# Kernel tuning notes

Hardware: AMD Instinct MI355X
Metric: run time of the kernel (lower is better)

The kernel has to match this reference:

```python
"""Interleaved hybrid streaming-encoder trunk (4 layers).

Layer i uses token mixer (i mod 2): even layers a chunk-causal gMLP spatial
gating unit, odd layers chunked band attention with a learned clipped
relative-position bias. Each layer is pre-RMSNorm + residual, followed by a
pre-RMSNorm SwiGLU FFN + residual. A final RMSNorm closes the trunk.

Inputs:  x (BATCH, SEQ, D_MODEL) float32 plus per-layer parameters.
Output:  (BATCH, SEQ, D_MODEL) float32.
"""
import jax, jax.numpy as jnp
from jax import lax

D_MODEL = 1024
BATCH = 2
SEQ = 8192
DEPTH = 4

CHUNK = 64
N_MIXERS = 2
EPS = 1e-6

SGU_BLOCK = 128
GMLP_HIDDEN = 2 * D_MODEL
SGU_GROUPS = 8
SGU_GROUP_DIM = GMLP_HIDDEN // SGU_GROUPS

N_HEADS = 16
HEAD_DIM = D_MODEL // N_HEADS
LEFT_CHUNKS = 8
BAND = (LEFT_CHUNKS + 1) * CHUNK
REL_MIN = -(CHUNK - 1)
REL_MAX = 128
N_REL = REL_MAX - REL_MIN + 1

D_FF = -(-(8 * D_MODEL) // (3 * 256)) * 256

N_A = (DEPTH + 1) // 2
N_B = DEPTH // 2


def rms_norm(x, g):
    xf = x.astype(jnp.float32)
    y = xf * lax.rsqrt(jnp.mean(xf * xf, axis=-1, keepdims=True) + EPS)
    return (y * g.astype(jnp.float32)).astype(x.dtype)


def gmlp_mixer(h, w_in, v_gain, w_s, b_s, w_out):
    """u * (W_s v + b) with W_s per channel group, block-causal at CHUNK granularity."""
    bsz, seq, _ = h.shape
    uv = jax.nn.gelu(h @ w_in)
    u, v = jnp.split(uv, 2, axis=-1)
    v = rms_norm(v, v_gain)
    nb = seq // SGU_BLOCK
    v = v.reshape(bsz, nb, SGU_BLOCK, SGU_GROUPS, SGU_GROUP_DIM)
    pos = jnp.arange(SGU_BLOCK)
    mask = (pos[None, :] // CHUNK) <= (pos[:, None] // CHUNK)
    w = w_s * mask.astype(w_s.dtype)[None]
    v = jnp.einsum('gpq,bnqgc->bnpgc', w, v) + b_s.T[None, None, :, :, None]
    y = u * v.reshape(bsz, seq, GMLP_HIDDEN)
    return y @ w_out


def chunk_attention(h, w_qkv, rel_bias, w_out):
    """Each CHUNK of queries attends to its own chunk and LEFT_CHUNKS previous chunks."""
    bsz, seq, _ = h.shape
    nc = seq // CHUNK
    qkv = (h @ w_qkv).reshape(bsz, seq, 3, N_HEADS, HEAD_DIM)
    q, k, v = qkv[:, :, 0], qkv[:, :, 1], qkv[:, :, 2]
    pad = LEFT_CHUNKS * CHUNK
    kp = jnp.pad(k, ((0, 0), (pad, 0), (0, 0), (0, 0)))
    vp = jnp.pad(v, ((0, 0), (pad, 0), (0, 0), (0, 0)))
    qi = jnp.arange(CHUNK)[:, None]
    kj = jnp.arange(BAND)[None, :]
    rel_idx = jnp.clip(qi - (kj - pad), REL_MIN, REL_MAX) - REL_MIN
    bias = rel_bias[:, rel_idx].astype(jnp.float32)
    scale = HEAD_DIM ** -0.5

    def one_chunk(c):
        start = c * CHUNK
        qc = lax.dynamic_slice_in_dim(q, start, CHUNK, axis=1)
        kc = lax.dynamic_slice_in_dim(kp, start, BAND, axis=1)
        vc = lax.dynamic_slice_in_dim(vp, start, BAND, axis=1)
        s = jnp.einsum('bqhd,bkhd->bhqk', qc, kc).astype(jnp.float32) * scale + bias
        valid = kj >= pad - start
        s = jnp.where(valid[None, None], s, -jnp.inf)
        p = jax.nn.softmax(s, axis=-1).astype(vc.dtype)
        return jnp.einsum('bhqk,bkhd->bqhd', p, vc)

    o = lax.map(one_chunk, jnp.arange(nc))
    o = jnp.moveaxis(o, 0, 1).reshape(bsz, seq, N_HEADS * HEAD_DIM)
    return o @ w_out


def swiglu(h, w_gate, w_up, w_down):
    return (jax.nn.silu(h @ w_gate) * (h @ w_up)) @ w_down


def setup_inputs(seed: int = 0) -> dict:
    key = jax.random.key(seed)
    ks = jax.random.split(key, 16)
    f32 = jnp.float32

    def nrm(k, shape, scale):
        return jax.random.normal(k, shape, f32) * scale

    return {
        "x": jax.random.normal(ks[0], (BATCH, SEQ, D_MODEL), f32),
        "norm_mix_g": 1.0 + nrm(ks[1], (DEPTH, D_MODEL), 0.05),
        "norm_ffn_g": 1.0 + nrm(ks[2], (DEPTH, D_MODEL), 0.05),
        "final_g": 1.0 + nrm(ks[3], (D_MODEL,), 0.05),
        "a_w_in": nrm(ks[4], (N_A, D_MODEL, 2 * GMLP_HIDDEN), D_MODEL ** -0.5),
        "a_v_gain": 1.0 + nrm(ks[5], (N_A, GMLP_HIDDEN), 0.05),
        "a_w_s": nrm(ks[6], (N_A, SGU_GROUPS, SGU_BLOCK, SGU_BLOCK), 0.5 * SGU_BLOCK ** -0.5),
        "a_b_s": 1.0 + nrm(ks[7], (N_A, SGU_GROUPS, SGU_BLOCK), 0.1),
        "a_w_out": nrm(ks[8], (N_A, GMLP_HIDDEN, D_MODEL), GMLP_HIDDEN ** -0.5),
        "b_w_qkv": nrm(ks[9], (N_B, D_MODEL, 3 * N_HEADS * HEAD_DIM), D_MODEL ** -0.5),
        "b_rel_bias": nrm(ks[10], (N_B, N_HEADS, N_REL), 0.5),
        "b_w_out": nrm(ks[11], (N_B, N_HEADS * HEAD_DIM, D_MODEL), (N_HEADS * HEAD_DIM) ** -0.5),
        "ffn_w_gate": nrm(ks[12], (DEPTH, D_MODEL, D_FF), D_MODEL ** -0.5),
        "ffn_w_up": nrm(ks[13], (DEPTH, D_MODEL, D_FF), D_MODEL ** -0.5),
        "ffn_w_down": nrm(ks[14], (DEPTH, D_FF, D_MODEL), D_FF ** -0.5),
    }


def reference(x, norm_mix_g, norm_ffn_g, final_g, a_w_in, a_v_gain, a_w_s, a_b_s,
              a_w_out, b_w_qkv, b_rel_bias, b_w_out, ffn_w_gate, ffn_w_up, ffn_w_down):
    for i in range(DEPTH):
        j = i // N_MIXERS
        hn = rms_norm(x, norm_mix_g[i])
        if i % N_MIXERS == 0:
            x = x + gmlp_mixer(hn, a_w_in[j], a_v_gain[j], a_w_s[j], a_b_s[j], a_w_out[j])
        else:
            x = x + chunk_attention(hn, b_w_qkv[j], b_rel_bias[j], b_w_out[j])
        hn = rms_norm(x, norm_ffn_g[i])
        x = x + swiglu(hn, ffn_w_gate[i], ffn_w_up[i], ffn_w_down[i])
    return rms_norm(x, final_g)
```

## Files before the change

kernel.hip:

```cpp
#include <hip/hip_runtime.h>
#include <cstdio>
#include <cstdint>
#ifndef PROBE
#define PROBE 0
#endif
namespace pg8 {
#define PG8_LAS __attribute__((address_space(3)))
typedef unsigned short bf16_t;
typedef short bf16x8 __attribute__((ext_vector_type(8)));
typedef float f32x4 __attribute__((ext_vector_type(4)));
typedef unsigned u32x4 __attribute__((ext_vector_type(4)));
constexpr int BM = 256, BK = 64, HALF = 128, HTB = HALF * BK * 2  , STAGE_BYTES = 8 * HTB, NXCD = 8, WGM = 8;

__host__ __device__ __forceinline__ int lds_byte(int r, int c) { const int st = (r >> 4) * 2 + (c >> 5), rr = r & 15, cc = c & 31, ob = rr * 64 + cc * 2; return st * 1024 + (ob ^ (((ob >> 9) & 1) << 5)); }
__host__ __device__ __forceinline__ void stage_rc(int b, int& R, int& C) { const int st = b / 1024, sb = b % 1024, swz = sb ^ (((sb >> 9) & 1) << 5); R = (st >> 1) * 16 + swz / 64; C = (st & 1) * 32 + (swz % 64) / 2; }
__host__ __device__ __forceinline__ int perm32(int rho) { const int n = rho >> 4, i = rho & 15; return 8 * (i >> 2) + 4 * n + (i & 3); }

struct Unit { int pm, pn; };
struct Gemm { const bf16_t* A; const bf16_t* Bt; int M, N, K, lda; };

struct StaticOrder {
    int nM, nN, nwg, G, c;
    __host__ __device__ void init(int M, int N, int G_, int c_) { nM = M / BM; nN = N / BM; nwg = nM * nN; G = G_; c = c_; }
    __host__ __device__ bool next(int i, Unit& u) const {
        const long L = (long)i * G + c; if (L >= nwg) return false;
        int wgid = (int)L; { const int q = nwg / NXCD, r = nwg % NXCD, xcd = wgid % NXCD, off = wgid / NXCD; wgid = (xcd < r ? xcd * (q + 1) : r * (q + 1) + (xcd - r) * q) + off; }
        const int nig = WGM * nN, gid = wgid / nig, fm = gid * WGM, gsz = (nM - fm) < WGM ? (nM - fm) : WGM;
        u.pm = fm + ((wgid % nig) % gsz); u.pn = (wgid % nig) / gsz; return true;
    }
    __device__ __forceinline__ void a_ready(const Unit&) const {}
    __device__ __forceinline__ void done(const Unit&) const {}
};

__device__ __forceinline__ unsigned cvt_pk_bf16(float lo, float hi) { unsigned r; asm volatile("v_cvt_pk_bf16_f32 %0, %1, %2" : "=v"(r) : "v"(lo), "v"(hi)); return r; }
typedef float f32x2 __attribute__((ext_vector_type(2)));
#ifndef STORE_WT
#define STORE_WT 1
#endif
__device__ __forceinline__ void store16(void* p, u32x4 v) {
#if STORE_WT
    asm volatile("global_store_dwordx4 %0, %1, off sc1\n\ts_nop 1" :: "v"(p), "v"(v) : "memory");
#else
    *(u32x4*)p = v;
#endif
}
__device__ __forceinline__ void store16f(void* p, f32x4 v) {
#if STORE_WT
    asm volatile("global_store_dwordx4 %0, %1, off sc1\n\ts_nop 1" :: "v"(p), "v"(v) : "memory");
#else
    *(f32x4*)p = v;
#endif
}
typedef unsigned u32x2 __attribute__((ext_vector_type(2)));
__device__ __forceinline__ void store8(void* p, u32x2 v) {
#if STORE_WT
    asm volatile("global_store_dwordx2 %0, %1, off sc1\n\ts_nop 1" :: "v"(p), "v"(v) : "memory");
#else
    *(u32x2*)p = v;
// ... 43 lines not shown
    static constexpr bool PERM = true, AFTER_DRAIN = false, PROBE_TWICE = false;
    bf16_t* O; int ldc; const float* xss; float* vss; int vtile0; float eps; RsTab rt;
    __device__ __forceinline__ void operator()(const f32x4 (&acc)[2][2][4][2], const Unit& u, int wr, int wc, int fr, int fq) const {
        const int row0 = u.pm * BM + wr * 64 + fr, col0 = u.pn * BM + wc * 32 + 8 * fq;
        float rs[2][4]; row_scales(xss, rt, u.pm, wr, fr, fq, 1.0f / 1024.0f, eps, rs);
        const bool isv = u.pn >= vtile0;
#pragma unroll
        for (int ai = 0; ai < 2; ++ai)
#pragma unroll
            for (int m = 0; m < 4; ++m) { const int row = row0 + ai * HALF + m * 16; bf16_t* rowp = O + (size_t)row * ldc + col0; const float r = rs[ai][m]; float ssq = 0.f;
#pragma unroll
                for (int bj = 0; bj < 2; ++bj) { f32x4 v0 = acc[ai][bj][m][0] * r, v1 = acc[ai][bj][m][1] * r;
#pragma unroll
                    for (int e = 0; e < 4; ++e) { v0[e] = gelu_tanh(v0[e]); v1[e] = gelu_tanh(v1[e]); }
                    ssq += (v0[0] * v0[0] + v0[1] * v0[1]) + (v0[2] * v0[2] + v0[3] * v0[3]) + (v1[0] * v1[0] + v1[1] * v1[1]) + (v1[2] * v1[2] + v1[3] * v1[3]);
                    u32x4 w; w.x = cvt_pk_bf16(v0[0], v0[1]); w.y = cvt_pk_bf16(v0[2], v0[3]); w.z = cvt_pk_bf16(v1[0], v1[1]); w.w = cvt_pk_bf16(v1[2], v1[3]);
                    store16(rowp + bj * HALF, w); }
                if (isv) { ssq += __shfl_xor(ssq, 16); ssq += __shfl_xor(ssq, 32); if (fq == 0) vss[(size_t)row * NSLOT_V + (u.pn - vtile0) * 4 + wc] = ssq; } }
    }
};
struct EpiSwiglu {
    static constexpr bool PERM = true, AFTER_DRAIN = false, PROBE_TWICE = true;
    bf16_t* O; int ldc; const float* xss; float eps; RsTab rt;
    __device__ __forceinline__ void operator()(const f32x4 (&acc)[2][2][4][2], const Unit& u, int wr, int wc, int fr, int fq) const {
        const int row0 = u.pm * BM + wr * 64 + fr, col0 = u.pn * HALF + wc * 32 + 8 * fq;
        float rs[2][4]; row_scales(xss, rt, u.pm, wr, fr, fq, 1.0f / 1024.0f, eps, rs);
#pragma unroll
        for (int ai = 0; ai < 2; ++ai)
#pragma unroll
            for (int m = 0; m < 4; ++m) { const int row = row0 + ai * HALF + m * 16; const float r = rs[ai][m] * (PROBE == 9 ? 0.5f : 1.0f);
                const f32x4 g0 = acc[ai][0][m][0] * r, g1 = acc[ai][0][m][1] * r, u0 = acc[ai][1][m][0] * r, u1 = acc[ai][1][m][1] * r;
                float o[8];
#pragma unroll
                for (int e = 0; e < 4; ++e) { o[e] = silu_mul(g0[e], u0[e]); o[4 + e] = silu_mul(g1[e], u1[e]); }
                u32x4 w; w.x = cvt_pk_bf16(o[0], o[1]); w.y = cvt_pk_bf16(o[2], o[3]); w.z = cvt_pk_bf16(o[4], o[5]); w.w = cvt_pk_bf16(o[6], o[7]);
                store16(O + (size_t)row * ldc + col0, w); }
    }
};
struct EpiQkv {
    static constexpr bool PERM = true, AFTER_DRAIN = false, PROBE_TWICE = false;
    bf16_t* O; int ldc; size_t split_stride; const float* xss; float eps; float scale0; RsTab rt;
    __device__ __forceinline__ void operator()(const f32x4 (&acc)[2][2][4][2], const Unit& u, int wr, int wc, int fr, int fq) const {
        const int t = u.pn >> 2; bf16_t* base = O + (size_t)t * split_stride; const float sc = (t == 0) ? scale0 : 1.0f;
        const int row0 = u.pm * BM + wr * 64 + fr, col0 = (u.pn & 3) * BM + wc * 32 + 8 * fq;
        float rs[2][4]; row_scales(xss, rt, u.pm, wr, fr, fq, 1.0f / 1024.0f, eps, rs);
#pragma unroll
        for (int ai = 0; ai < 2; ++ai)
#pragma unroll
            for (int m = 0; m < 4; ++m) { const int row = row0 + ai * HALF + m * 16; bf16_t* rowp = base + (size_t)row * ldc + col0; const float r = rs[ai][m] * sc;
// ... 51 lines not shown
#define PG8_SB(b, h) ((4 + (b) * 2 + (h)) * HTB)
#define PG8_STAGE(bufoff, gbase, voff) do { _Pragma("unroll") for (int _i = 0; _i < 2; ++_i) \
        __builtin_amdgcn_global_load_lds((const unsigned*)((const char*)(gbase) + (voff)[_i]), (PG8_LAS unsigned*)(lds + (bufoff) + ldsw + _i * 8192), 16, 0, 0); } while (0)
#define PG8_LDA(dst, b, h) do { _Pragma("unroll") for (int m = 0; m < 4; ++m) _Pragma("unroll") for (int k = 0; k < 2; ++k) dst[m][k] = *(const PG8_LAS bf16x8*)(lds + PG8_SA(b, h) + aoff + m * 2048 + k * 1024); } while (0)
#define PG8_LDB(dst, b, h) do { _Pragma("unroll") for (int n = 0; n < 2; ++n) _Pragma("unroll") for (int k = 0; k < 2; ++k) dst[n][k] = *(const PG8_LAS bf16x8*)(lds + PG8_SB(b, h) + boff + n * 2048 + k * 1024); } while (0)
#define PG8_MMA(ai, bj, At, Bt) do { __builtin_amdgcn_s_setprio(1); _Pragma("unroll") for (int m = 0; m < 4; ++m) _Pragma("unroll") for (int n = 0; n < 2; ++n) _Pragma("unroll") for (int k = 0; k < 2; ++k) \
        acc[ai][bj][m][n] = __builtin_amdgcn_mfma_f32_16x16x32_bf16(Bt[n][k], At[m][k], acc[ai][bj][m][n], 0, 0, 0); __builtin_amdgcn_s_setprio(0); } while (0)
#define PG8_WAIT_V(n) asm volatile("s_waitcnt vmcnt(" #n ")" ::: "memory")
#define PG8_WAIT_L(n) asm volatile("s_waitcnt lgkmcnt(" #n ")" ::: "memory")
#define PG8_BAR __builtin_amdgcn_s_barrier()
#define PG8_SCHED __builtin_amdgcn_sched_barrier(0)
    Unit cur, nxt; int ui = 0;
    if (!S.next(0, cur)) return;
    f32x4 acc[2][2][4][2];
#pragma unroll
    for (int a = 0; a < 2; ++a)
#pragma unroll
        for (int b = 0; b < 2; ++b)
#pragma unroll
            for (int m = 0; m < 4; ++m)
#pragma unroll
                for (int n = 0; n < 2; ++n) acc[a][b][m][n] = (f32x4){0.f, 0.f, 0.f, 0.f};
    bf16x8 At[4][2], B0[2][2], B1[2][2];
    const char* cA = (const char*)g.A + (size_t)cur.pm * tstepA; const char* cB = (const char*)g.Bt + (size_t)cur.pn * tstep;
    S.a_ready(cur);
    if constexpr (SP2) {
        PG8_STAGE(PG8_SB(0, 0), cB, voffB); PG8_STAGE(PG8_SB(0, 1), cB + hstep, voffB); PG8_STAGE(PG8_SA(0, 0), cA, voffA); PG8_STAGE(PG8_SA(0, 1), cA + hstepA, voffA);
        if (wr == 1) PG8_BAR;
        PG8_WAIT_V(2); PG8_BAR;
        PG8_STAGE(PG8_SB(1, 0), cB + kstep, voffB); PG8_STAGE(PG8_SA(1, 0), cA + kstep, voffA); PG8_STAGE(PG8_SB(1, 1), cB + hstep + kstep, voffB);
        PG8_WAIT_V(6); PG8_BAR;
    } else {
        PG8_STAGE(PG8_SB(0, 0), cB, voffB); PG8_STAGE(PG8_SA(0, 0), cA, voffA); PG8_STAGE(PG8_SB(0, 1), cB + hstep, voffB); PG8_STAGE(PG8_SA(0, 1), cA + hstepA, voffA);
        if (wr == 1) PG8_BAR;
        PG8_WAIT_V(4); PG8_BAR;
        PG8_STAGE(PG8_SB(1, 0), cB + kstep, voffB); PG8_STAGE(PG8_SA(1, 0), cA + kstep, voffA); PG8_STAGE(PG8_SB(1, 1), cB + hstep + kstep, voffB);
        PG8_WAIT_V(6); PG8_BAR;
    }
    for (;;) {
        const bool has_next = S.next(ui + 1, nxt);
        const char* nA = has_next ? (const char*)g.A + (size_t)nxt.pm * tstepA : cA; const char* nB = has_next ? (const char*)g.Bt + (size_t)nxt.pn * tstep : cB;
        const int ntl = (PROBE == 9 && Epi::PROBE_TWICE) ? 2 * nt : nt;
        for (int t = 0; t < ntl; t += 2) {
            const bool last = (t == ntl - 2);
            const int t1 = (t + 1 >= nt) ? t + 1 - nt : t + 1, t2 = (t + 2 >= nt) ? t + 2 - nt : t + 2;
            const char* a1 = cA + (size_t)t1 * kstep;
            const char* a2 = last ? nA : cA + (size_t)t2 * kstep; const char* b2 = last ? nB : cB + (size_t)t2 * kstep;
            const char* a3 = a2 + kstep; const char* b3 = b2 + kstep;
            if (last && has_next) S.a_ready(nxt);
            if constexpr (SP2) {
            PG8_LDB(B0, 0, 0); PG8_LDB(B1, 0, 1); PG8_SCHED; PG8_LDA(At, 0, 0); PG8_STAGE(PG8_SA(1, 1), a1 + hstepA, voffA);
            PG8_WAIT_V(8); PG8_WAIT_L(0); PG8_BAR; PG8_MMA(0, 0, At, B0); PG8_MMA(0, 1, At, B1); PG8_BAR; PG8_SCHED;
            PG8_LDA(At, 0, 1); PG8_STAGE(PG8_SB(0, 0), b2, voffB); PG8_STAGE(PG8_SB(0, 1), b2 + hstep, voffB); PG8_STAGE(PG8_SA(0, 0), a2, voffA);
            PG8_WAIT_V(8); PG8_WAIT_L(0); PG8_BAR; PG8_MMA(1, 0, At, B0); PG8_MMA(1, 1, At, B1); PG8_BAR; PG8_SCHED;
            PG8_LDB(B0, 1, 0); PG8_LDB(B1, 1, 1); PG8_SCHED; PG8_LDA(At, 1, 0); PG8_STAGE(PG8_SA(0, 1), a2 + hstepA, voffA);
            PG8_WAIT_V(8); PG8_WAIT_L(0); PG8_BAR; PG8_MMA(0, 0, At, B0); PG8_MMA(0, 1, At, B1); PG8_BAR; PG8_SCHED;
            PG8_LDA(At, 1, 1); PG8_STAGE(PG8_SB(1, 0), b3, voffB); PG8_STAGE(PG8_SB(1, 1), b3 + hstep, voffB); PG8_STAGE(PG8_SA(1, 0), a3, voffA);
            PG8_WAIT_V(8); PG8_WAIT_L(0); PG8_BAR; PG8_MMA(1, 0, At, B0); PG8_MMA(1, 1, At, B1); PG8_BAR; PG8_SCHED;
            } else {
            PG8_LDB(B0, 0, 0); PG8_SCHED; PG8_LDA(At, 0, 0); PG8_STAGE(PG8_SA(1, 1), a1 + hstepA, voffA);
            PG8_WAIT_L(8); PG8_BAR; PG8_WAIT_L(0); PG8_MMA(0, 0, At, B0); PG8_BAR; PG8_SCHED;
            PG8_LDB(B1, 0, 1); PG8_STAGE(PG8_SB(0, 0), b2, voffB);
            PG8_BAR; PG8_WAIT_L(0); PG8_MMA(0, 1, At, B1); PG8_BAR;
            PG8_LDA(At, 0, 1); PG8_STAGE(PG8_SA(0, 0), a2, voffA);
            PG8_BAR; PG8_WAIT_L(0); PG8_MMA(1, 0, At, B0); PG8_BAR; PG8_SCHED;
            PG8_STAGE(PG8_SB(0, 1), b2 + hstep, voffB);
            PG8_WAIT_V(6); PG8_BAR; PG8_MMA(1, 1, At, B1); PG8_BAR;
            PG8_LDB(B0, 1, 0); PG8_SCHED; PG8_LDA(At, 1, 0); PG8_STAGE(PG8_SA(0, 1), a2 + hstepA, voffA);
            PG8_WAIT_L(8); PG8_BAR; PG8_WAIT_L(0); PG8_MMA(0, 0, At, B0); PG8_BAR; PG8_SCHED;
            PG8_LDB(B1, 1, 1); PG8_STAGE(PG8_SB(1, 0), b3, voffB);
            PG8_BAR; PG8_WAIT_L(0); PG8_MMA(0, 1, At, B1); PG8_BAR;
            PG8_LDA(At, 1, 1); PG8_STAGE(PG8_SA(1, 0), a3, voffA);
            PG8_BAR; PG8_WAIT_L(0); PG8_MMA(1, 0, At, B0); PG8_BAR; PG8_SCHED;
            PG8_STAGE(PG8_SB(1, 1), b3 + hstep, voffB);
            PG8_WAIT_V(6); PG8_BAR; PG8_MMA(1, 1, At, B1); PG8_BAR;
            }
        }
        if constexpr (ALIGN_EPI) { if (wr == 0) PG8_BAR; }
        if constexpr (!Epi::AFTER_DRAIN) { E(acc, cur, wr, wc, fr, fq); if (PROBE == 8 && Epi::PROBE_TWICE) { asm volatile("" ::: "memory"); E(acc, cur, wr, wc, fr, fq); } S.done(cur); }
        if (!has_next) break;
#pragma unroll
        for (int a = 0; a < 2; ++a)
#pragma unroll
            for (int b = 0; b < 2; ++b)
#pragma unroll
                for (int m = 0; m < 4; ++m)
#pragma unroll
                    for (int n = 0; n < 2; ++n) acc[a][b][m][n] = (f32x4){0.f, 0.f, 0.f, 0.f};
        cur = nxt; cA = nA; cB = nB; ++ui;
        if constexpr (ALIGN_EPI) { if (wr == 1) PG8_BAR; }
    }
    PG8_WAIT_V(0);
    if constexpr (!ALIGN_EPI) { if (wr == 0) PG8_BAR; }
    PG8_BAR;
    if constexpr (Epi::AFTER_DRAIN) { E.fused(acc, cur, wr, wc, fr, fq, lds, wid, lane); S.done(cur); }
#undef PG8_SA
#undef PG8_SB
#undef PG8_STAGE
#undef PG8_LDA
#undef PG8_LDB
#undef PG8_MMA
#undef PG8_WAIT_V
#undef PG8_WAIT_L
#undef PG8_BAR
#undef PG8_SCHED
}
}

constexpr int NWAVES = 8;
constexpr int BATCH = 2, SEQ = 8192, D = 1024, DEPTH = 4, M = BATCH * SEQ;
constexpr int GH = 2048, GH2 = 4096, SGU_G = 8, SGU_P = 128, SGU_C = 256;
constexpr int NH = 16, HD = 64, NREL = 192, CHUNK = 64;
constexpr int FF = 2816, FF2 = 5632;
constexpr float EPS = 1e-6f;
constexpr float LOG2E = 1.4426950408889634f;
constexpr float QSCALE = 0.125f * LOG2E;

#ifndef MK_PER_PHASE
#define MK_PER_PHASE 0
#endif
constexpr int N_PHASES = 22;

constexpr size_t MiB = 1u << 20;
constexpr size_t WS_CTL = 0, CTL_ZERO_BYTES = 64 * 1024;
constexpr size_t WS_XSS = 1 * MiB;
constexpr size_t WS_VSS = 2 * MiB;
constexpr size_t WS_W = 4 * MiB;
constexpr size_t WS_XB = 110 * MiB;
constexpr size_t WS_ACT = 142 * MiB;
constexpr size_t WS_END = 270 * MiB;
constexpr size_t WO_IN = 0, WO_AOUT = 8388608, WO_QKV = 12582912, WO_BOUT = 18874368, WO_GU = 20971520, WO_DN = 44040192, WO_END = 55574528;
static_assert(WS_W + WO_END * 2 <= WS_XB && WS_XB + (size_t)M * D * 2 <= WS_ACT && WS_ACT + (size_t)M * GH2 * 2 <= WS_END, "d_ws map");
constexpr int CW_BAR = 1024;

constexpr int RING_OFF = 0, RING_BYTES = 131072;
constexpr int LDSCTL_OFF = RING_BYTES, MISC_OFF = LDSCTL_OFF + 320, RSTAB_OFF = LDSCTL_OFF + 1024;
// ... 70 lines not shown
        unsigned nloc = b.st[0], nx = b.st[1];
        if (nloc == 0u) { xcd_barrier_complete(bar, bx_, nloc, nx); b.st[0] = nloc; b.st[1] = nx; }
        const unsigned old = xb_add(&bar[XB_XSUB(bx_)], 1u);
        const unsigned gen = old / nloc;
        if (old + 1u == (gen + 1u) * nloc) {
            __builtin_amdgcn_fence(__ATOMIC_RELEASE, "agent");
            asm volatile("s_waitcnt vmcnt(0)" ::: "memory");
            const unsigned og = xb_add(&bar[XB_TOP], 1u);
            const unsigned tg = og / nx;
            if (og + 1u == (tg + 1u) * nx) xb_add(&bar[XB_TOPGEN], 1u);
            else XB_SPIN(xb_ld(&bar[XB_TOPGEN]) == tg, bar);
            __builtin_amdgcn_fence(__ATOMIC_ACQUIRE, "agent");
            xb_add(&bar[XB_XGEN(bx_)], 1u);
            asm volatile("s_waitcnt vmcnt(0)" ::: "memory");
        } else {
            XB_SPIN(xb_ld(&bar[XB_XGEN(bx_)]) == gen, bar);
            __builtin_amdgcn_fence(__ATOMIC_ACQUIRE, "agent");
            asm volatile("s_waitcnt vmcnt(0)" ::: "memory");
        }
    }
    __syncthreads();
}

__device__ __forceinline__ void p0_transpose_item(const float* W, const float* gain, int K, int N, bf16* WT, int drow0, int k0, int n0, LAS unsigned* scr, int lane) {
    const int kp = lane >> 4, n4 = lane & 15;
    f32x4 w[8][2];
    const float* src = W + (size_t)(k0 + 2 * kp) * N + n0 + 4 * n4;
#pragma unroll
    for (int i = 0; i < 8; ++i) { w[i][0] = *(const f32x4*)(src + (size_t)(8 * i) * N); w[i][1] = *(const f32x4*)(src + (size_t)(8 * i + 1) * N); }
    if (gain) {
#pragma unroll
        for (int i = 0; i < 8; ++i) { const float g0 = gain[k0 + 8 * i + 2 * kp], g1 = gain[k0 + 8 * i + 2 * kp + 1]; w[i][0] = w[i][0] * g0; w[i][1] = w[i][1] * g1; }
    }
#pragma unroll
    for (int i = 0; i < 8; ++i)
#pragma unroll
        for (int e = 0; e < 4; ++e) scr[(4 * n4 + e) * 33 + 4 * i + kp] = pk2(w[i][0][e], w[i][1][e]);
    LDS_WAIT(); asm volatile("" ::: "memory");
    const int c = lane & 7;
#pragma unroll
    for (int jn = 0; jn < 8; ++jn) { const int n = (lane >> 3) + 8 * jn; const LAS unsigned* s = scr + n * 33 + 4 * c;
        v4u o; o.x = s[0]; o.y = s[1]; o.z = s[2]; o.w = s[3];
        pg8::store16(WT + (size_t)(drow0 + n) * K + k0 + 8 * c, o); }
    LDS_WAIT(); asm volatile("" ::: "memory");
}
struct Ptrs {
    const float *x, *norm_mix_g, *norm_ffn_g, *final_g, *a_w_in, *a_v_gain, *a_w_s, *a_b_s, *a_w_out, *b_w_qkv, *b_rel_bias, *b_w_out, *ffn_w_gate, *ffn_w_up, *ffn_w_down;
    float* out; bf16* wt; bf16* xb; bf16* act; float* xss; float* vss;
};
__device__ __forceinline__ void p0_prologue(const Ptrs& P, LAS unsigned char* lds, int vcu, int G, int wave, int lane) {
    LAS unsigned* scr = (LAS unsigned*)(lds + RING_OFF + wave * 16384);
    const int gw = vcu * NWAVES + wave, NGW = G * NWAVES;
    constexpr int I_IN = 16 * 64, I_AOUT = 32 * 16, I_QKV = 16 * 48, I_BOUT = 16 * 16, I_GU = 16 * 44, I_DN = 44 * 16;
    constexpr int NITEMS = 2 * I_IN + 2 * I_AOUT + 2 * I_QKV + 2 * I_BOUT + 8 * I_GU + 4 * I_DN;
    for (int it = gw; it < NITEMS; it += NGW) {
        int r = it; const float* W; const float* gain = nullptr; bf16* dst; int K, N, mode = 0;
        if (r < 2 * I_IN) { const int j = r / I_IN; r -= j * I_IN; W = P.a_w_in + (size_t)j * D * GH2; gain = P.norm_mix_g + (2 * j) * D; K = D; N = GH2; dst = P.wt + WO_IN + (size_t)j * D * GH2; }
        else if ((r -= 2 * I_IN) < 2 * I_AOUT) { const int j = r / I_AOUT; r -= j * I_AOUT; W = P.a_w_out + (size_t)j * GH * D; K = GH; N = D; dst = P.wt + WO_AOUT + (size_t)j * GH * D; }
        else if ((r -= 2 * I_AOUT) < 2 * I_QKV) { const int j = r / I_QKV; r -= j * I_QKV; W = P.b_w_qkv + (size_t)j * D * 3 * D; gain = P.norm_mix_g + (2 * j + 1) * D; K = D; N = 3 * D; dst = P.wt + WO_QKV + (size_t)j * D * 3 * D; }
        else if ((r -= 2 * I_QKV) < 2 * I_BOUT) { const int j = r / I_BOUT; r -= j * I_BOUT; W = P.b_w_out + (size_t)j * D * D; K = D; N = D; dst = P.wt + WO_BOUT + (size_t)j * D * D; }
        else if ((r -= 2 * I_BOUT) < 4 * I_GU) { const int i = r / I_GU; r -= i * I_GU; W = P.ffn_w_gate + (size_t)i * D * FF; gain = P.norm_ffn_g + i * D; K = D; N = FF; dst = P.wt + WO_GU + (size_t)i * D * FF2; mode = 1; }
        else if ((r -= 4 * I_GU) < 4 * I_GU) { const int i = r / I_GU; r -= i * I_GU; W = P.ffn_w_up + (size_t)i * D * FF; gain = P.norm_ffn_g + i * D; K = D; N = FF; dst = P.wt + WO_GU + (size_t)i * D * FF2; mode = 2; }
        else { r -= 4 * I_GU; const int i = r / I_DN; r -= i * I_DN; W = P.ffn_w_down + (size_t)i * FF * D; K = FF; N = D; dst = P.wt + WO_DN + (size_t)i * FF * D; }
        const int nblk = N / 64, kb = r / nblk, nb = r % nblk, k0 = 64 * kb, n0 = 64 * nb;
        const int drow0 = (mode == 0) ? n0 : ((n0 >> 7) * 256 + (n0 & 127) + (mode == 2 ? 128 : 0));
        p0_transpose_item(W, gain, K, N, dst, drow0, k0, n0, scr, lane);
    }
    for (int m = gw; m < M; m += 2 * NGW) {
        const int m2 = (m + NGW < M) ? m + NGW : m;
        const GAS f32x4* xr = (const GAS f32x4*)(P.x + (size_t)m * D) + lane; const GAS f32x4* xr2 = (const GAS f32x4*)(P.x + (size_t)m2 * D) + lane; f32x4 v[4], v2[4]; float s = 0.f, s2 = 0.f;
#pragma unroll
        for (int j = 0; j < 4; ++j) { v[j] = xr[64 * j]; v2[j] = xr2[64 * j]; }
#pragma unroll
        for (int j = 0; j < 4; ++j) { s += (v[j].x * v[j].x + v[j].y * v[j].y) + (v[j].z * v[j].z + v[j].w * v[j].w); s2 += (v2[j].x * v2[j].x + v2[j].y * v2[j].y) + (v2[j].z * v2[j].z + v2[j].w * v2[j].w); }
        s = wave_sum(s); s2 = wave_sum(s2);
        GAS unsigned long long* o8 = (GAS unsigned long long*)(P.xb + (size_t)m * D) + lane; GAS unsigned long long* o82 = (GAS unsigned long long*)(P.xb + (size_t)m2 * D) + lane;
#pragma unroll
        for (int j = 0; j < 4; ++j) { o8[64 * j] = (unsigned long long)pk2(v[j].x, v[j].y) | ((unsigned long long)pk2(v[j].z, v[j].w) << 32);
            o82[64 * j] = (unsigned long long)pk2(v2[j].x, v2[j].y) | ((unsigned long long)pk2(v2[j].z, v2[j].w) << 32); }
        if (lane < pg8::NSLOT_X) { P.xss[(size_t)m * pg8::NSLOT_X + lane] = (lane == 0) ? s : 0.f; P.xss[(size_t)m2 * pg8::NSLOT_X + lane] = (lane == 0) ? s2 : 0.f; }
    }
}

constexpr int SP_A_PITCH = 272, SP_V_PITCH = 528;
constexpr int SP_A_OFF = 0, SP_V_OFF = 36864, SP_R_OFF = 106496;
typedef short v4i16_t __attribute__((ext_vector_type(4)));
__device__ __forceinline__ s16x4 tr_read(const LAS unsigned char* p) { return __builtin_bit_cast(s16x4, __builtin_amdgcn_ds_read_tr16_b64_v4i16((LAS v4i16_t*)p)); }
template <bool DRY> __device__ __forceinline__ void spatial_phase(const Ptrs& P, int j, LAS unsigned char* lds, int vcu, int G, int tid, int wave, int lane) {
    asm volatile("" : "+v"(tid), "+v"(lane));
// ... 145 lines not shown
            for (int i = 0; i < 4; ++i) { const int row = i * 8 + (lane >> 3), ch = lane & 7; const v4u v = *(const LAS v4u*)(stg + row * 64 + ch * 8); *(v4u*)(Ow + (size_t)row * D + ch * 8) = v; } }
        __syncthreads();
    }
}
#undef MX3

__device__ __forceinline__ void final_phase(const Ptrs& P, int vcu, int G, int wave, int lane) {
    asm volatile("" : "+v"(lane));
    const int gw = vcu * NWAVES + wave, NGW = G * NWAVES;
    f32x4 gn[4];
#pragma unroll
    for (int j = 0; j < 4; ++j) gn[j] = ((const f32x4*)P.final_g)[lane + 64 * j];
    for (int m = gw; m < M; m += NGW) {
        const f32x4 sv = *(const f32x4*)(P.xss + (size_t)m * pg8::NSLOT_X + (lane & 3) * 4);
        float s = (sv[0] + sv[1]) + (sv[2] + sv[3]); s += __shfl_xor(s, 1); s += __shfl_xor(s, 2);
        const float r = __builtin_amdgcn_rsqf(s * (1.0f / D) + EPS);
        const GAS v2u* xr = (const GAS v2u*)(P.xb + (size_t)m * D) + lane;
        GAS f32x4* orow = (GAS f32x4*)(P.out + (size_t)m * D) + lane;
#pragma unroll
        for (int j = 0; j < 4; ++j) { const v2u w = xr[64 * j]; const f32x4 v = {bf_lo(w.x), bf_hi(w.x), bf_lo(w.y), bf_hi(w.y)}; orow[64 * j] = v * r * gn[j]; }
    }
}

struct Args { const float* in[15]; float* out; unsigned char* ws; int ph_lo, ph_hi; };
static_assert(sizeof(Args) == 17 * 8 + 8, "Args has no padding");
__global__ void __launch_bounds__(NWAVES * 64, 2) trunk_fwd(Args args) {
    extern __shared__ __attribute__((aligned(16))) unsigned char lds_raw[];
    LAS unsigned char* lds = (LAS unsigned char*)lds_raw;
    volatile LAS unsigned* MISC = (volatile LAS unsigned*)(lds + MISC_OFF);
    const int tid = threadIdx.x, lane = tid & 63, wave = __builtin_amdgcn_readfirstlane(tid >> 6);
    const int G = gridDim.x; const int bx = blockIdx.x; const int vcu = (G % 8 == 0) ? (bx % 8) * (G / 8) + bx / 8 : bx;
    unsigned char* ws = args.ws;
    gu32* ctl = (gu32*)(ws + WS_CTL);
    Ptrs P;
    P.x = args.in[0]; P.norm_mix_g = args.in[1]; P.norm_ffn_g = args.in[2]; P.final_g = args.in[3]; P.a_w_in = args.in[4]; P.a_v_gain = args.in[5]; P.a_w_s = args.in[6]; P.a_b_s = args.in[7];
    P.a_w_out = args.in[8]; P.b_w_qkv = args.in[9]; P.b_rel_bias = args.in[10]; P.b_w_out = args.in[11]; P.ffn_w_gate = args.in[12]; P.ffn_w_up = args.in[13]; P.ffn_w_down = args.in[14];
    P.out = args.out; P.wt = (bf16*)(ws + WS_W); P.xb = (bf16*)(ws + WS_XB); P.act = (bf16*)(ws + WS_ACT); P.xss = (float*)(ws + WS_XSS); P.vss = (float*)(ws + WS_VSS);
    for (int u = tid; u < (LDS_BYTES - LDSCTL_OFF) / 4; u += NWAVES * 64) ((LAS unsigned*)(lds + LDSCTL_OFF))[u] = 0u;
    __syncthreads();
    XcdBarrier bar; bar.bar = (unsigned*)(ctl + CW_BAR); bar.x = 0; bar.st = nullptr;
    if (!MK_PER_PHASE) bar = xcd_barrier_post((unsigned*)(ctl + CW_BAR), MISC + 8);
    const int lo = args.ph_lo, hi = args.ph_hi;
#define RS_TABLE(S) pg8::RsTab rt{(const LAS float*)(lds + RSTAB_OFF), -1}; { pg8::Unit u0_; if (S.next(0, u0_)) { rt.pm = u0_.pm; pg8::build_rs_table(P.xss, u0_.pm, (LAS float*)(lds + RSTAB_OFF), tid, 1.0f / D, EPS); } }
#ifndef DBG_MASK
#define DBG_MASK 0xff
#endif
#if MK_PER_PHASE
#define IN(k) (lo <= (k) && (k) < hi)
#else
#define IN(k) true
#endif
#define SEAM(k) do { if (IN(k) && IN((k) + 1)) { xcd_barrier(bar); if (PROBE == 1) xcd_barrier(bar); } } while (0)

    if ((DBG_MASK & 1) && IN(0)) { p0_prologue(P, lds, vcu, G, wave, lane); if (PROBE == 2) { __syncthreads(); p0_prologue(P, lds, vcu, G, wave, lane); } }
    SEAM(0);
#pragma unroll 1
    for (int layer = 0; layer < DEPTH; ++layer) {
        const int j = layer >> 1, ph = 1 + 5 * layer;
        const bf16* wgu = P.wt + WO_GU + (size_t)layer * D * FF2; const bf16* wdn = P.wt + WO_DN + (size_t)layer * FF * D;
        if ((layer & 1) == 0) {
            if ((DBG_MASK & 2) && IN(ph)) { pg8::Gemm g{P.xb, P.wt + WO_IN + (size_t)j * D * GH2, M, GH2, D, D}; pg8::StaticOrder S; S.init(M, GH2, G, bx);
                RS_TABLE(S);
                pg8::EpiGeluStats E{P.act, GH2, P.xss, P.vss, GH / 256, EPS, rt};
                pg8::gemm_phase<pg8::EpiGeluStats, pg8::StaticOrder, true, true>(lds + RING_OFF, g, S, E);
                if (PROBE == 5) { __syncthreads(); pg8::gemm_phase<pg8::EpiGeluStats, pg8::StaticOrder, true, true>(lds + RING_OFF, g, S, E); } }
            SEAM(ph);
            if ((DBG_MASK & 4) && IN(ph + 1)) { if (PROBE == 4) spatial_phase<true>(P, j, lds, vcu, G, tid, wave, lane); spatial_phase<false>(P, j, lds, vcu, G, tid, wave, lane); }
            SEAM(ph + 1);
            if ((DBG_MASK & 8) && IN(ph + 2)) { pg8::Gemm g{P.act, P.wt + WO_AOUT + (size_t)j * GH * D, M, D, GH, GH2}; pg8::StaticOrder S; S.init(M, D, G, bx);
                pg8::EpiResid E{P.xb, P.xss, D};
                pg8::gemm_phase<pg8::EpiResid, pg8::StaticOrder, false, true>(lds + RING_OFF, g, S, E); }
            SEAM(ph + 2);
        } else {
            if ((DBG_MASK & 16) && IN(ph)) { pg8::Gemm g{P.xb, P.wt + WO_QKV + (size_t)j * D * 3 * D, M, 3 * D, D, D}; pg8::StaticOrder S; S.init(M, 3 * D, G, bx);
                RS_TABLE(S);
                pg8::EpiQkv E{P.act, D, (size_t)M * D, P.xss, EPS, QSCALE, rt};
                pg8::gemm_phase<pg8::EpiQkv, pg8::StaticOrder, true, true>(lds + RING_OFF, g, S, E);
                if (PROBE == 7) { __syncthreads(); pg8::gemm_phase<pg8::EpiQkv, pg8::StaticOrder, true, true>(lds + RING_OFF, g, S, E); } }
            SEAM(ph);
            if ((DBG_MASK & 32) && IN(ph + 1)) { if (PROBE == 3) attn_phase<true>(P, j, lds, vcu, G, tid, wave, lane); attn_phase<false>(P, j, lds, vcu, G, tid, wave, lane); }
            SEAM(ph + 1);
            if ((DBG_MASK & 8) && IN(ph + 2)) { pg8::Gemm g{P.act, P.wt + WO_BOUT + (size_t)j * D * D, M, D, D, D}; pg8::StaticOrder S; S.init(M, D, G, bx);
                pg8::EpiResid E{P.xb, P.xss, D};
                pg8::gemm_phase<pg8::EpiResid, pg8::StaticOrder, false, true>(lds + RING_OFF, g, S, E); }
            SEAM(ph + 2);
        }
        if ((DBG_MASK & 64) && IN(ph + 3)) { pg8::Gemm g{P.xb, wgu, M, FF2, D, D}; pg8::StaticOrder S; S.init(M, FF2, G, bx);
            RS_TABLE(S);
            pg8::EpiSwiglu E{P.act, FF, P.xss, EPS, rt};
            pg8::gemm_phase<pg8::EpiSwiglu, pg8::StaticOrder, true, true>(lds + RING_OFF, g, S, E);
            if (PROBE == 6) { __syncthreads(); pg8::gemm_phase<pg8::EpiSwiglu, pg8::StaticOrder, true, true>(lds + RING_OFF, g, S, E); } }
        SEAM(ph + 3);
        if ((DBG_MASK & 8) && IN(ph + 4)) { pg8::Gemm g{P.act, wdn, M, D, FF, FF}; pg8::StaticOrder S; S.init(M, D, G, bx);
            pg8::EpiResid E{P.xb, P.xss, D};
            pg8::gemm_phase<pg8::EpiResid, pg8::StaticOrder, false, true>(lds + RING_OFF, g, S, E); }
        SEAM(ph + 4);
    }
    if ((DBG_MASK & 128) && IN(N_PHASES - 1)) final_phase(P, vcu, G, wave, lane);
#undef IN
#undef SEAM
}

extern "C" void kernel_launch(void* const* d_in, const int* in_sizes, int n_in, void* d_out, int out_size, void* d_ws, size_t ws_size, hipStream_t stream) {
    static int grid = 0;
    if (grid == 0) {
        if (n_in != 15 || in_sizes[0] != M * D || out_size != M * D || ws_size < WS_END) { fprintf(stderr, "kernel_launch: unexpected shapes (n_in %d, in0 %d, out %d, ws %zu < %zu); nothing launched\n", n_in, n_in > 0 ? in_sizes[0] : -1, out_size, ws_size, (size_t)WS_END); grid = -1; return; }
        int dev = 0, cus = 0, per_cu = 0;
        if (hipGetDevice(&dev) != hipSuccess || hipDeviceGetAttribute(&cus, hipDeviceAttributeMultiprocessorCount, dev) != hipSuccess) { grid = -1; return; }
        if (hipFuncSetAttribute((const void*)trunk_fwd, hipFuncAttributeMaxDynamicSharedMemorySize, LDS_BYTES) != hipSuccess) { fprintf(stderr, "kernel_launch: hipFuncSetAttribute failed\n"); grid = -1; return; }
        if (hipOccupancyMaxActiveBlocksPerMultiprocessor(&per_cu, (const void*)trunk_fwd, NWAVES * 64, LDS_BYTES) != hipSuccess || per_cu < 1) { fprintf(stderr, "kernel_launch: occupancy query reports %d workgroups per CU; nothing launched\n", per_cu); (void)hipGetLastError(); grid = -1; return; }
        grid = cus;
    }
    if (grid < 0) return;
    if (hipMemsetAsync((char*)d_ws + WS_CTL, 0, CTL_ZERO_BYTES, stream) != hipSuccess) return;
    Args a{};
    for (int i = 0; i < 15; ++i) a.in[i] = (const float*)d_in[i];
// ... 9 lines not shown
```

Measured before the change: 2.001 ms.

## Split SwiGLU gate/up GEMM tail into half-width tiles for better wave balance

```diff
diff --git a/kernel.hip b/kernel.hip
--- a/kernel.hip
+++ b/kernel.hip
@@ -16,7 +16,7 @@
 __host__ __device__ __forceinline__ void stage_rc(int b, int& R, int& C) { const int st = b / 1024, sb = b % 1024, swz = sb ^ (((sb >> 9) & 1) << 5); R = (st >> 1) * 16 + swz / 64; C = (st & 1) * 32 + (swz % 64) / 2; }
 __host__ __device__ __forceinline__ int perm32(int rho) { const int n = rho >> 4, i = rho & 15; return 8 * (i >> 2) + 4 * n + (i & 3); }
 
-struct Unit { int pm, pn; };
+struct Unit { int pm, pn, hf; };
 struct Gemm { const bf16_t* A; const bf16_t* Bt; int M, N, K, lda; };
 
 struct StaticOrder {
@@ -26,14 +26,33 @@
         const long L = (long)i * G + c; if (L >= nwg) return false;
         int wgid = (int)L; { const int q = nwg / NXCD, r = nwg % NXCD, xcd = wgid % NXCD, off = wgid / NXCD; wgid = (xcd < r ? xcd * (q + 1) : r * (q + 1) + (xcd - r) * q) + off; }
         const int nig = WGM * nN, gid = wgid / nig, fm = gid * WGM, gsz = (nM - fm) < WGM ? (nM - fm) : WGM;
-        u.pm = fm + ((wgid % nig) % gsz); u.pn = (wgid % nig) / gsz; return true;
-    }
+        u.pm = fm + ((wgid % nig) % gsz); u.pn = (wgid % nig) / gsz; u.hf = 0; return true;
+    }
+    static constexpr bool HAS_HALF = false;
+    __host__ __device__ int brow(const Unit& u) const { return u.pn * BM; }
     __device__ __forceinline__ void a_ready(const Unit&) const {}
     __device__ __forceinline__ void done(const Unit&) const {}
 };
 
 __device__ __forceinline__ unsigned cvt_pk_bf16(float lo, float hi) { unsigned r; asm volatile("v_cvt_pk_bf16_f32 %0, %1, %2" : "=v"(r) : "v"(lo), "v"(hi)); return r; }
 typedef float f32x2 __attribute__((ext_vector_type(2)));
+struct FfnOrder {
+    StaticOrder so; int nfull_rounds, G, c, NFULL;
+    static constexpr bool HAS_HALF = true;
+    __host__ __device__ void init(int M, int NFULL_, int G_, int c_) { NFULL = NFULL_; so.init(M, NFULL_ * BM, G_, c_); G = G_; c = c_; nfull_rounds = (c_ < so.nwg) ? (so.nwg - c_ + G_ - 1) / G_ : 0; }
+    __host__ __device__ bool next(int i, Unit& u) const {
+        if (i < nfull_rounds) return so.next(i, u);
+        const int k = i - nfull_rounds;
+        const int nh = so.nM * 4; const int hu = k * G + c; if (hu >= nh) return false;
+        if (G == 256 && so.nM == 64) { Unit f; so.next(0, f); u.pm = f.pm; u.pn = f.pn & 3; }
+        else { u.pm = hu % so.nM; u.pn = hu / so.nM; }
+        u.hf = 1; return true;
+    }
+    __host__ __device__ int brow(const Unit& u) const { return u.hf ? NFULL * BM + u.pn * HALF : u.pn * BM; }
+    __device__ __forceinline__ void a_ready(const Unit&) const {}
+    __device__ __forceinline__ void done(const Unit&) const {}
+};
+
 #ifndef STORE_WT
 #define STORE_WT 1
 #endif
@@ -123,9 +142,21 @@
 struct EpiSwiglu {
     static constexpr bool PERM = true, AFTER_DRAIN = false, PROBE_TWICE = true;
     bf16_t* O; int ldc; const float* xss; float eps; RsTab rt;
+    int half_col0;
     __device__ __forceinline__ void operator()(const f32x4 (&acc)[2][2][4][2], const Unit& u, int wr, int wc, int fr, int fq) const {
         const int row0 = u.pm * BM + wr * 64 + fr, col0 = u.pn * HALF + wc * 32 + 8 * fq;
         float rs[2][4]; row_scales(xss, rt, u.pm, wr, fr, fq, 1.0f / 1024.0f, eps, rs);
+        if (u.hf) {
+            const int hc = half_col0 + u.pn * 64 + wc * 16 + 4 * fq;
+#pragma unroll
+            for (int ai = 0; ai < 2; ++ai)
+#pragma unroll
+                for (int m = 0; m < 4; ++m) { const int row = row0 + ai * HALF + m * 16; const float r = rs[ai][m];
+                    const f32x4 g0 = acc[ai][0][m][0] * r, u0 = acc[ai][0][m][1] * r;
+                    u32x2 w; w.x = cvt_pk_bf16(silu_mul(g0[0], u0[0]), silu_mul(g0[1], u0[1])); w.y = cvt_pk_bf16(silu_mul(g0[2], u0[2]), silu_mul(g0[3], u0[3]));
+                    *(u32x2*)(O + (size_t)row * ldc + hc) = w; }
+            return;
+        }
 #pragma unroll
         for (int ai = 0; ai < 2; ++ai)
 #pragma unroll
@@ -223,7 +254,7 @@
 #pragma unroll
                 for (int n = 0; n < 2; ++n) acc[a][b][m][n] = (f32x4){0.f, 0.f, 0.f, 0.f};
     bf16x8 At[4][2], B0[2][2], B1[2][2];
-    const char* cA = (const char*)g.A + (size_t)cur.pm * tstepA; const char* cB = (const char*)g.Bt + (size_t)cur.pn * tstep;
+    const char* cA = (const char*)g.A + (size_t)cur.pm * tstepA; const char* cB = (const char*)g.Bt + (size_t)S.brow(cur) * K * 2;
     S.a_ready(cur);
     if constexpr (SP2) {
         PG8_STAGE(PG8_SB(0, 0), cB, voffB); PG8_STAGE(PG8_SB(0, 1), cB + hstep, voffB); PG8_STAGE(PG8_SA(0, 0), cA, voffA); PG8_STAGE(PG8_SA(0, 1), cA + hstepA, voffA);
@@ -240,7 +271,8 @@
     }
     for (;;) {
         const bool has_next = S.next(ui + 1, nxt);
-        const char* nA = has_next ? (const char*)g.A + (size_t)nxt.pm * tstepA : cA; const char* nB = has_next ? (const char*)g.Bt + (size_t)nxt.pn * tstep : cB;
+        const char* nA = has_next ? (const char*)g.A + (size_t)nxt.pm * tstepA : cA; const char* nB = has_next ? (const char*)g.Bt + (size_t)S.brow(nxt) * K * 2 : cB;
+        const bool full = !(Sched::HAS_HALF && cur.hf);
         const int ntl = (PROBE == 9 && Epi::PROBE_TWICE) ? 2 * nt : nt;
         for (int t = 0; t < ntl; t += 2) {
             const bool last = (t == ntl - 2);
@@ -250,31 +282,31 @@
             const char* a3 = a2 + kstep; const char* b3 = b2 + kstep;
             if (last && has_next) S.a_ready(nxt);
             if constexpr (SP2) {
-            PG8_LDB(B0, 0, 0); PG8_LDB(B1, 0, 1); PG8_SCHED; PG8_LDA(At, 0, 0); PG8_STAGE(PG8_SA(1, 1), a1 + hstepA, voffA);
-            PG8_WAIT_V(8); PG8_WAIT_L(0); PG8_BAR; PG8_MMA(0, 0, At, B0); PG8_MMA(0, 1, At, B1); PG8_BAR; PG8_SCHED;
+            PG8_LDB(B0, 0, 0); if (full) PG8_LDB(B1, 0, 1); PG8_SCHED; PG8_LDA(At, 0, 0); PG8_STAGE(PG8_SA(1, 1), a1 + hstepA, voffA);
+            PG8_WAIT_V(8); PG8_WAIT_L(0); PG8_BAR; PG8_MMA(0, 0, At, B0); if (full) PG8_MMA(0, 1, At, B1); PG8_BAR; PG8_SCHED;
             PG8_LDA(At, 0, 1); PG8_STAGE(PG8_SB(0, 0), b2, voffB); PG8_STAGE(PG8_SB(0, 1), b2 + hstep, voffB); PG8_STAGE(PG8_SA(0, 0), a2, voffA);
-            PG8_WAIT_V(8); PG8_WAIT_L(0); PG8_BAR; PG8_MMA(1, 0, At, B0); PG8_MMA(1, 1, At, B1); PG8_BAR; PG8_SCHED;
-            PG8_LDB(B0, 1, 0); PG8_LDB(B1, 1, 1); PG8_SCHED; PG8_LDA(At, 1, 0); PG8_STAGE(PG8_SA(0, 1), a2 + hstepA, voffA);
-            PG8_WAIT_V(8); PG8_WAIT_L(0); PG8_BAR; PG8_MMA(0, 0, At, B0); PG8_MMA(0, 1, At, B1); PG8_BAR; PG8_SCHED;
+            PG8_WAIT_V(8); PG8_WAIT_L(0); PG8_BAR; PG8_MMA(1, 0, At, B0); if (full) PG8_MMA(1, 1, At, B1); PG8_BAR; PG8_SCHED;
+            PG8_LDB(B0, 1, 0); if (full) PG8_LDB(B1, 1, 1); PG8_SCHED; PG8_LDA(At, 1, 0); PG8_STAGE(PG8_SA(0, 1), a2 + hstepA, voffA);
+            PG8_WAIT_V(8); PG8_WAIT_L(0); PG8_BAR; PG8_MMA(0, 0, At, B0); if (full) PG8_MMA(0, 1, At, B1); PG8_BAR; PG8_SCHED;
             PG8_LDA(At, 1, 1); PG8_STAGE(PG8_SB(1, 0), b3, voffB); PG8_STAGE(PG8_SB(1, 1), b3 + hstep, voffB); PG8_STAGE(PG8_SA(1, 0), a3, voffA);
-            PG8_WAIT_V(8); PG8_WAIT_L(0); PG8_BAR; PG8_MMA(1, 0, At, B0); PG8_MMA(1, 1, At, B1); PG8_BAR; PG8_SCHED;
+            PG8_WAIT_V(8); PG8_WAIT_L(0); PG8_BAR; PG8_MMA(1, 0, At, B0); if (full) PG8_MMA(1, 1, At, B1); PG8_BAR; PG8_SCHED;
             } else {
             PG8_LDB(B0, 0, 0); PG8_SCHED; PG8_LDA(At, 0, 0); PG8_STAGE(PG8_SA(1, 1), a1 + hstepA, voffA);
             PG8_WAIT_L(8); PG8_BAR; PG8_WAIT_L(0); PG8_MMA(0, 0, At, B0); PG8_BAR; PG8_SCHED;
             PG8_LDB(B1, 0, 1); PG8_STAGE(PG8_SB(0, 0), b2, voffB);
-            PG8_BAR; PG8_WAIT_L(0); PG8_MMA(0, 1, At, B1); PG8_BAR;
+            PG8_BAR; PG8_WAIT_L(0); if (full) PG8_MMA(0, 1, At, B1); PG8_BAR;
             PG8_LDA(At, 0, 1); PG8_STAGE(PG8_SA(0, 0), a2, voffA);
             PG8_BAR; PG8_WAIT_L(0); PG8_MMA(1, 0, At, B0); PG8_BAR; PG8_SCHED;
             PG8_STAGE(PG8_SB(0, 1), b2 + hstep, voffB);
-            PG8_WAIT_V(6); PG8_BAR; PG8_MMA(1, 1, At, B1); PG8_BAR;
+            PG8_WAIT_V(6); PG8_BAR; if (full) PG8_MMA(1, 1, At, B1); PG8_BAR;
             PG8_LDB(B0, 1, 0); PG8_SCHED; PG8_LDA(At, 1, 0); PG8_STAGE(PG8_SA(0, 1), a2 + hstepA, voffA);
             PG8_WAIT_L(8); PG8_BAR; PG8_WAIT_L(0); PG8_MMA(0, 0, At, B0); PG8_BAR; PG8_SCHED;
             PG8_LDB(B1, 1, 1); PG8_STAGE(PG8_SB(1, 0), b3, voffB);
-            PG8_BAR; PG8_WAIT_L(0); PG8_MMA(0, 1, At, B1); PG8_BAR;
+            PG8_BAR; PG8_WAIT_L(0); if (full) PG8_MMA(0, 1, At, B1); PG8_BAR;
             PG8_LDA(At, 1, 1); PG8_STAGE(PG8_SA(1, 0), a3, voffA);
             PG8_BAR; PG8_WAIT_L(0); PG8_MMA(1, 0, At, B0); PG8_BAR; PG8_SCHED;
             PG8_STAGE(PG8_SB(1, 1), b3 + hstep, voffB);
-            PG8_WAIT_V(6); PG8_BAR; PG8_MMA(1, 1, At, B1); PG8_BAR;
+            PG8_WAIT_V(6); PG8_BAR; if (full) PG8_MMA(1, 1, At, B1); PG8_BAR;
             }
         }
         if constexpr (ALIGN_EPI) { if (wr == 0) PG8_BAR; }
@@ -312,7 +344,7 @@
 constexpr int BATCH = 2, SEQ = 8192, D = 1024, DEPTH = 4, M = BATCH * SEQ;
 constexpr int GH = 2048, GH2 = 4096, SGU_G = 8, SGU_P = 128, SGU_C = 256;
 constexpr int NH = 16, HD = 64, NREL = 192, CHUNK = 64;
-constexpr int FF = 2816, FF2 = 5632;
+constexpr int FF = 2816, FF2 = 5632, FF_NFULL = 20;
 constexpr float EPS = 1e-6f;
 constexpr float LOG2E = 1.4426950408889634f;
 constexpr float QSCALE = 0.125f * LOG2E;
@@ -429,7 +461,7 @@
     __syncthreads();
 }
 
-__device__ __forceinline__ void p0_transpose_item(const float* W, const float* gain, int K, int N, bf16* WT, int drow0, int k0, int n0, LAS unsigned* scr, int lane) {
+__device__ __forceinline__ void p0_transpose_item(const float* W, const float* gain, int K, int N, bf16* WT, int drow0, bool sp, int k0, int n0, LAS unsigned* scr, int lane) {
     const int kp = lane >> 4, n4 = lane & 15;
     f32x4 w[8][2];
     const float* src = W + (size_t)(k0 + 2 * kp) * N + n0 + 4 * n4;
@@ -448,7 +480,8 @@
 #pragma unroll
     for (int jn = 0; jn < 8; ++jn) { const int n = (lane >> 3) + 8 * jn; const LAS unsigned* s = scr + n * 33 + 4 * c;
         v4u o; o.x = s[0]; o.y = s[1]; o.z = s[2]; o.w = s[3];
-        pg8::store16(WT + (size_t)(drow0 + n) * K + k0 + 8 * c, o); }
+        const int dr = sp ? ((n >> 4) * 32 + ((n & 15) >> 2) * 8 + (n & 3)) : n;
+        pg8::store16(WT + (size_t)(drow0 + dr) * K + k0 + 8 * c, o); }
     LDS_WAIT(); asm volatile("" ::: "memory");
 }
 struct Ptrs {
@@ -470,8 +503,9 @@
         else if ((r -= 4 * I_GU) < 4 * I_GU) { const int i = r / I_GU; r -= i * I_GU; W = P.ffn_w_up + (size_t)i * D * FF; gain = P.norm_ffn_g + i * D; K = D; N = FF; dst = P.wt + WO_GU + (size_t)i * D * FF2; mode = 2; }
         else { r -= 4 * I_GU; const int i = r / I_DN; r -= i * I_DN; W = P.ffn_w_down + (size_t)i * FF * D; K = FF; N = D; dst = P.wt + WO_DN + (size_t)i * FF * D; }
         const int nblk = N / 64, kb = r / nblk, nb = r % nblk, k0 = 64 * kb, n0 = 64 * nb;
-        const int drow0 = (mode == 0) ? n0 : ((n0 >> 7) * 256 + (n0 & 127) + (mode == 2 ? 128 : 0));
-        p0_transpose_item(W, gain, K, N, dst, drow0, k0, n0, scr, lane);
+        const bool sp = (mode != 0) && (n0 >= FF_NFULL * 128);
+        const int drow0 = (mode == 0) ? n0 : sp ? (FF_NFULL * 256 + ((n0 - FF_NFULL * 128) >> 6) * 128 + (mode == 2 ? 4 : 0)) : ((n0 >> 7) * 256 + (n0 & 127) + (mode == 2 ? 128 : 0));
+        p0_transpose_item(W, gain, K, N, dst, drow0, sp, k0, n0, scr, lane);
     }
     for (int m = gw; m < M; m += 2 * NGW) {
         const int m2 = (m + NGW < M) ? m + NGW : m;
@@ -663,6 +697,7 @@
     }
 }
 
+__device__ __forceinline__ int launder_s(int x) { asm volatile("" : "+s"(x)); return x; }
 struct Args { const float* in[15]; float* out; unsigned char* ws; int ph_lo, ph_hi; };
 static_assert(sizeof(Args) == 17 * 8 + 8, "Args has no padding");
 __global__ void __launch_bounds__(NWAVES * 64, 2) trunk_fwd(Args args) {
@@ -700,7 +735,7 @@
         const int j = layer >> 1, ph = 1 + 5 * layer;
         const bf16* wgu = P.wt + WO_GU + (size_t)layer * D * FF2; const bf16* wdn = P.wt + WO_DN + (size_t)layer * FF * D;
         if ((layer & 1) == 0) {
-            if ((DBG_MASK & 2) && IN(ph)) { pg8::Gemm g{P.xb, P.wt + WO_IN + (size_t)j * D * GH2, M, GH2, D, D}; pg8::StaticOrder S; S.init(M, GH2, G, bx);
+            if ((DBG_MASK & 2) && IN(ph)) { pg8::Gemm g{P.xb, P.wt + WO_IN + (size_t)j * D * GH2, M, GH2, D, D}; pg8::StaticOrder S; S.init(M, GH2, G, launder_s(bx));
                 RS_TABLE(S);
                 pg8::EpiGeluStats E{P.act, GH2, P.xss, P.vss, GH / 256, EPS, rt};
                 pg8::gemm_phase<pg8::EpiGeluStats, pg8::StaticOrder, true, true>(lds + RING_OFF, g, S, E);
@@ -708,12 +743,12 @@
             SEAM(ph);
             if ((DBG_MASK & 4) && IN(ph + 1)) { if (PROBE == 4) spatial_phase<true>(P, j, lds, vcu, G, tid, wave, lane); spatial_phase<false>(P, j, lds, vcu, G, tid, wave, lane); }
             SEAM(ph + 1);
-            if ((DBG_MASK & 8) && IN(ph + 2)) { pg8::Gemm g{P.act, P.wt + WO_AOUT + (size_t)j * GH * D, M, D, GH, GH2}; pg8::StaticOrder S; S.init(M, D, G, bx);
+            if ((DBG_MASK & 8) && IN(ph + 2)) { pg8::Gemm g{P.act, P.wt + WO_AOUT + (size_t)j * GH * D, M, D, GH, GH2}; pg8::StaticOrder S; S.init(M, D, G, launder_s(bx));
                 pg8::EpiResid E{P.xb, P.xss, D};
                 pg8::gemm_phase<pg8::EpiResid, pg8::StaticOrder, false, true>(lds + RING_OFF, g, S, E); }
             SEAM(ph + 2);
         } else {
-            if ((DBG_MASK & 16) && IN(ph)) { pg8::Gemm g{P.xb, P.wt + WO_QKV + (size_t)j * D * 3 * D, M, 3 * D, D, D}; pg8::StaticOrder S; S.init(M, 3 * D, G, bx);
+            if ((DBG_MASK & 16) && IN(ph)) { pg8::Gemm g{P.xb, P.wt + WO_QKV + (size_t)j * D * 3 * D, M, 3 * D, D, D}; pg8::StaticOrder S; S.init(M, 3 * D, G, launder_s(bx));
                 RS_TABLE(S);
                 pg8::EpiQkv E{P.act, D, (size_t)M * D, P.xss, EPS, QSCALE, rt};
                 pg8::gemm_phase<pg8::EpiQkv, pg8::StaticOrder, true, true>(lds + RING_OFF, g, S, E);
@@ -721,18 +756,17 @@
             SEAM(ph);
             if ((DBG_MASK & 32) && IN(ph + 1)) { if (PROBE == 3) attn_phase<true>(P, j, lds, vcu, G, tid, wave, lane); attn_phase<false>(P, j, lds, vcu, G, tid, wave, lane); }
             SEAM(ph + 1);
-            if ((DBG_MASK & 8) && IN(ph + 2)) { pg8::Gemm g{P.act, P.wt + WO_BOUT + (size_t)j * D * D, M, D, D, D}; pg8::StaticOrder S; S.init(M, D, G, bx);
+            if ((DBG_MASK & 8) && IN(ph + 2)) { pg8::Gemm g{P.act, P.wt + WO_BOUT + (size_t)j * D * D, M, D, D, D}; pg8::StaticOrder S; S.init(M, D, G, launder_s(bx));
                 pg8::EpiResid E{P.xb, P.xss, D};
                 pg8::gemm_phase<pg8::EpiResid, pg8::StaticOrder, false, true>(lds + RING_OFF, g, S, E); }
             SEAM(ph + 2);
         }
-        if ((DBG_MASK & 64) && IN(ph + 3)) { pg8::Gemm g{P.xb, wgu, M, FF2, D, D}; pg8::StaticOrder S; S.init(M, FF2, G, bx);
+        if ((DBG_MASK & 64) && IN(ph + 3)) { pg8::Gemm g{P.xb, wgu, M, FF2, D, D}; pg8::FfnOrder S; S.init(M, FF_NFULL, G, launder_s(bx));
             RS_TABLE(S);
-            pg8::EpiSwiglu E{P.act, FF, P.xss, EPS, rt};
-            pg8::gemm_phase<pg8::EpiSwiglu, pg8::StaticOrder, true, true>(lds + RING_OFF, g, S, E);
-            if (PROBE == 6) { __syncthreads(); pg8::gemm_phase<pg8::EpiSwiglu, pg8::StaticOrder, true, true>(lds + RING_OFF, g, S, E); } }
+            pg8::EpiSwiglu E{P.act, FF, P.xss, EPS, rt, FF_NFULL * 128};
+            pg8::gemm_phase<pg8::EpiSwiglu, pg8::FfnOrder, true, true>(lds + RING_OFF, g, S, E); }
         SEAM(ph + 3);
-        if ((DBG_MASK & 8) && IN(ph + 4)) { pg8::Gemm g{P.act, wdn, M, D, FF, FF}; pg8::StaticOrder S; S.init(M, D, G, bx);
+        if ((DBG_MASK & 8) && IN(ph + 4)) { pg8::Gemm g{P.act, wdn, M, D, FF, FF}; pg8::StaticOrder S; S.init(M, D, G, launder_s(bx));
             pg8::EpiResid E{P.xb, P.xss, D};
             pg8::gemm_phase<pg8::EpiResid, pg8::StaticOrder, false, true>(lds + RING_OFF, g, S, E); }
         SEAM(ph + 4);
```

New measurement: 1.978 ms. About the same (-1.2%).
